# Kernel tuning notes

Measured on AMD Instinct MI355X. Metric: run time of the kernel, lower is better.

## Reference

```python
import math
import jax, jax.numpy as jnp
from jax import lax
import numpy as np

D_MODEL = 1024
BATCH = 4
SEQ = 4096
DEPTH = 1

PLE_DIM = 256
DN_HEADS = 8
DN_DK = 128
DN_DV = 128
DN_CONV = 4
DN_CHUNK = 64
DN_QK_W = DN_HEADS * DN_DK
DN_V_W = DN_HEADS * DN_DV
DN_CONV_CH = 2 * DN_QK_W + DN_V_W
MLA_HEADS = 8
MLA_Q_LORA = 384
MLA_KV_LORA = 256
MLA_NOPE = 128
MLA_ROPE = 64
MLA_V = 128
MLA_V_W = MLA_HEADS * MLA_V
ROPE_BASE = 10000.0
Q_BLOCK = 128
FFN_HIDDEN = -(-8 * D_MODEL // (3 * 256)) * 256
DEEPNORM_ALPHA = (2.0 * DEPTH) ** 0.25
DEEPNORM_BETA = (8.0 * DEPTH) ** -0.25
IN_SIZES = (DN_CONV_CH, DN_V_W, DN_HEADS, DN_HEADS, MLA_Q_LORA, MLA_KV_LORA, MLA_ROPE, D_MODEL, D_MODEL)
D_IN = sum(IN_SIZES)
SPLIT_IDX = tuple(int(v) for v in np.cumsum(IN_SIZES)[:-1])
NEG_BIG = -1e30


def layer_norm(t, g, b, eps=1e-5):
    tf = t.astype(jnp.float32)
    mu = jnp.mean(tf, axis=-1, keepdims=True)
    var = jnp.mean(jnp.square(tf - mu), axis=-1, keepdims=True)
    return ((tf - mu) * lax.rsqrt(var + eps) * g.astype(jnp.float32) + b.astype(jnp.float32)).astype(t.dtype)


def rms_norm(t, w, eps=1e-6):
    tf = t.astype(jnp.float32)
    return tf * lax.rsqrt(jnp.mean(jnp.square(tf), axis=-1, keepdims=True) + eps) * w.astype(jnp.float32)


def l2_normalize(t, eps=1e-6):
    tf = t.astype(jnp.float32)
    return tf * lax.rsqrt(jnp.sum(jnp.square(tf), axis=-1, keepdims=True) + eps)


def rope_tables(positions):
    inv_freq = ROPE_BASE ** (-jnp.arange(0, MLA_ROPE, 2, dtype=jnp.float32) / MLA_ROPE)
    ang = positions.astype(jnp.float32)[..., None] * inv_freq
    return jnp.cos(ang), jnp.sin(ang)


def apply_rope(t, cos, sin):
    t1, t2 = jnp.split(t.astype(jnp.float32), 2, axis=-1)
    return jnp.concatenate([t1 * cos - t2 * sin, t2 * cos + t1 * sin], axis=-1)


def causal_depthwise_conv(t, w):
    width, ch = w.shape
    return lax.conv_general_dilated(t, w[:, None, :].astype(t.dtype), window_strides=(1,), padding=[(width - 1, 0)], dimension_numbers=('NWC', 'WIO', 'NWC'), feature_group_count=ch)


def gated_delta_rule(q, k, v, beta, g):
    b, s, h, dk = q.shape
    dv = v.shape[-1]
    c = DN_CHUNK
    n = s // c

    def chunk(t):
        return jnp.swapaxes(t.reshape((b, n, c) + t.shape[2:]), 2, 3)

    q, k, v, beta, g = (chunk(t) for t in (q, k, v, beta, g))
    g = jnp.cumsum(g, axis=-1)
    tril = jnp.tril(jnp.ones((c, c), dtype=bool))
    strict = jnp.tril(jnp.ones((c, c), dtype=bool), k=-1)
    diff = g[..., :, None] - g[..., None, :]
    decay = jnp.where(tril, jnp.exp(jnp.where(tril, diff, 0.0)), 0.0)
    k_beta = k * beta[..., None]
    l_mat = jnp.where(strict, jnp.einsum('bnhid,bnhjd->bnhij', k_beta, k) * decay, 0.0)
    eye = jnp.eye(c, dtype=q.dtype)
    t_inv = lax.linalg.triangular_solve(eye + l_mat, jnp.broadcast_to(eye, l_mat.shape), left_side=True, lower=True, unit_diagonal=True)
    u = jnp.einsum('bnhij,bnhje->bnhie', t_inv, v * beta[..., None])
    w = jnp.einsum('bnhij,bnhjd->bnhid', t_inv, k_beta * jnp.exp(g)[..., None])
    intra = jnp.where(tril, jnp.einsum('bnhid,bnhjd->bnhij', q, k) * decay, 0.0)
    q_dec = q * jnp.exp(g)[..., None]
    g_last = g[..., -1]
    k_tail = k * jnp.exp(g_last[..., None] - g)[..., None]

    def step(state, xs):
        w_c, u_c, q_c, a_c, kt_c, gl_c = xs
        v_new = u_c - jnp.einsum('bhcd,bhde->bhce', w_c, state)
        o_c = jnp.einsum('bhcd,bhde->bhce', q_c, state) + jnp.einsum('bhij,bhje->bhie', a_c, v_new)
        state = state * jnp.exp(gl_c)[..., None, None] + jnp.einsum('bhcd,bhce->bhde', kt_c, v_new)
        return state, o_c

    xs = tuple(jnp.moveaxis(t, 1, 0) for t in (w, u, q_dec, intra, k_tail, g_last))
    state0 = jnp.zeros((b, h, dk, dv), q.dtype)
    _, o = lax.scan(step, state0, xs)
    return jnp.transpose(o, (1, 0, 3, 2, 4)).reshape(b, s, h, dv)


def mla_attention(q_lat, q_rope, c_kv, k_rope):
    b, s, h, c = q_lat.shape
    nblk = s // Q_BLOCK
    scale = (MLA_NOPE + MLA_ROPE) ** -0.5
    ckv = c_kv.astype(jnp.float32)
    kr = k_rope.astype(jnp.float32)
    key_idx = jnp.arange(s)

    def blocks(t):
        return jnp.swapaxes(t.reshape((b, nblk, Q_BLOCK) + t.shape[2:]), 0, 1)

    def one_block(args):
        ql, qr, blk = args
        sc = (jnp.einsum('bqhc,bkc->bhqk', ql, ckv) + jnp.einsum('bqhr,bkr->bhqk', qr, kr)) * scale
        q_idx = blk * Q_BLOCK + jnp.arange(Q_BLOCK)
        sc = jnp.where(key_idx[None, :] <= q_idx[:, None], sc, NEG_BIG)
        pr = jax.nn.softmax(sc, axis=-1)
        return jnp.einsum('bhqk,bkc->bqhc', pr, ckv)

    out = lax.map(one_block, (blocks(q_lat.astype(jnp.float32)), blocks(q_rope.astype(jnp.float32)), jnp.arange(nblk)))
    return jnp.swapaxes(out, 0, 1).reshape(b, s, h, c)


def setup_inputs(seed: int = 0) -> dict:
    key = jax.random.key(seed)
    ks = jax.random.split(key, 32)

    def nrm(k, shape, scale):
        return jax.random.normal(k, shape, jnp.float32) * scale

    x = nrm(ks[0], (BATCH, SEQ, D_MODEL), 1.0)
    p = nrm(ks[1], (DEPTH, BATCH, SEQ, PLE_DIM), 1.0)
    positions = jax.random.randint(ks[2], (BATCH, 1), 0, 1024, dtype=jnp.int32) + jnp.arange(SEQ, dtype=jnp.int32)[None, :]
    w_in = nrm(ks[3], (DEPTH, D_MODEL, D_IN), D_MODEL ** -0.5)
    conv_w = nrm(ks[4], (DEPTH, DN_CONV, DN_CONV_CH), DN_CONV ** -0.5)
    dn_a_log = jnp.log(jax.random.uniform(ks[5], (DEPTH, DN_HEADS), jnp.float32, 1.0, 16.0))
    dt = jnp.exp(jax.random.uniform(ks[6], (DEPTH, DN_HEADS), jnp.float32, math.log(1e-3), math.log(1e-1)))
    dn_dt_bias = dt + jnp.log(-jnp.expm1(-dt))
    dn_norm_w = 1.0 + nrm(ks[7], (DEPTH, DN_DV), 0.01)
    q_norm_w = 1.0 + nrm(ks[8], (DEPTH, MLA_Q_LORA), 0.01)
    w_uq = nrm(ks[9], (DEPTH, MLA_Q_LORA, MLA_HEADS, MLA_NOPE + MLA_ROPE), MLA_Q_LORA ** -0.5)
    kv_norm_w = 1.0 + nrm(ks[10], (DEPTH, MLA_KV_LORA), 0.01)
    w_uk = nrm(ks[11], (DEPTH, MLA_KV_LORA, MLA_HEADS, MLA_NOPE), MLA_KV_LORA ** -0.5)
    w_uv = nrm(ks[12], (DEPTH, MLA_KV_LORA, MLA_HEADS, MLA_V), MLA_KV_LORA ** -0.5)
    w_br_dn = nrm(ks[13], (DEPTH, DN_V_W, D_MODEL), DN_V_W ** -0.5)
    w_br_mla = nrm(ks[14], (DEPTH, MLA_V_W, D_MODEL), MLA_V_W ** -0.5)
    w_o = nrm(ks[15], (DEPTH, D_MODEL, D_MODEL), D_MODEL ** -0.5 * DEEPNORM_BETA)
    ln1_g = 1.0 + nrm(ks[16], (DEPTH, D_MODEL), 0.01)
    ln1_b = nrm(ks[17], (DEPTH, D_MODEL), 0.01)
    w_ffn_in = nrm(ks[18], (DEPTH, D_MODEL, 2 * FFN_HIDDEN), D_MODEL ** -0.5)
    w_ffn_out = nrm(ks[19], (DEPTH, FFN_HIDDEN, D_MODEL), FFN_HIDDEN ** -0.5 * DEEPNORM_BETA)
    w_ple = nrm(ks[20], (DEPTH, PLE_DIM, D_MODEL), PLE_DIM ** -0.5 * DEEPNORM_BETA)
    w_ple_gate = nrm(ks[21], (DEPTH, D_MODEL, D_MODEL), D_MODEL ** -0.5)
    ln2_g = 1.0 + nrm(ks[22], (DEPTH, D_MODEL), 0.01)
    ln2_b = nrm(ks[23], (DEPTH, D_MODEL), 0.01)
    return {'x': x, 'p': p, 'positions': positions, 'w_in': w_in, 'conv_w': conv_w, 'dn_a_log': dn_a_log, 'dn_dt_bias': dn_dt_bias, 'dn_norm_w': dn_norm_w, 'q_norm_w': q_norm_w, 'w_uq': w_uq, 'kv_norm_w': kv_norm_w, 'w_uk': w_uk, 'w_uv': w_uv, 'w_br_dn': w_br_dn, 'w_br_mla': w_br_mla, 'w_o': w_o, 'ln1_g': ln1_g, 'ln1_b': ln1_b, 'w_ffn_in': w_ffn_in, 'w_ffn_out': w_ffn_out, 'w_ple': w_ple, 'w_ple_gate': w_ple_gate, 'ln2_g': ln2_g, 'ln2_b': ln2_b}


def reference(x, p, positions, w_in, conv_w, dn_a_log, dn_dt_bias, dn_norm_w, q_norm_w, w_uq, kv_norm_w, w_uk, w_uv, w_br_dn, w_br_mla, w_o, ln1_g, ln1_b, w_ffn_in, w_ffn_out, w_ple, w_ple_gate, ln2_g, ln2_b):
    b, s, _ = x.shape
    cos, sin = rope_tables(positions)
    h = x
    for i in range(DEPTH):
        proj = h @ w_in[i]
        qkv, z, b_raw, a_raw, cq, ckv, kr, gate_dn, gate_mla = jnp.split(proj, SPLIT_IDX, axis=-1)

        qkv = jax.nn.silu(causal_depthwise_conv(qkv, conv_w[i]))
        dq, dk, dv = jnp.split(qkv, [DN_QK_W, 2 * DN_QK_W], axis=-1)
        dq = l2_normalize(dq.reshape(b, s, DN_HEADS, DN_DK)) * (DN_DK ** -0.5)
        dk = l2_normalize(dk.reshape(b, s, DN_HEADS, DN_DK))
        dv = dv.reshape(b, s, DN_HEADS, DN_DV).astype(jnp.float32)
        beta = jax.nn.sigmoid(b_raw.astype(jnp.float32))
        g = -jnp.exp(dn_a_log[i].astype(jnp.float32)) * jax.nn.softplus(a_raw.astype(jnp.float32) + dn_dt_bias[i].astype(jnp.float32))
        o_dn = gated_delta_rule(dq, dk, dv, beta, g)
        o_dn = rms_norm(o_dn, dn_norm_w[i]) * jax.nn.silu(z.reshape(b, s, DN_HEADS, DN_DV).astype(jnp.float32))
        y_dn = o_dn.reshape(b, s, DN_V_W).astype(h.dtype) @ w_br_dn[i]

        c_q = rms_norm(cq, q_norm_w[i]).astype(h.dtype)
        q_full = jnp.einsum('bsc,chd->bshd', c_q, w_uq[i])
        q_nope, q_rope = jnp.split(q_full, [MLA_NOPE], axis=-1)
        q_rope = apply_rope(q_rope, cos[:, :, None, :], sin[:, :, None, :])
        c_kv = rms_norm(ckv, kv_norm_w[i])
        k_rope = apply_rope(kr, cos, sin)
        q_lat = jnp.einsum('bshd,chd->bshc', q_nope.astype(jnp.float32), w_uk[i].astype(jnp.float32))
        out_lat = mla_attention(q_lat, q_rope, c_kv, k_rope)
        o_mla = jnp.einsum('bshc,chd->bshd', out_lat, w_uv[i].astype(jnp.float32))
        y_mla = o_mla.reshape(b, s, MLA_V_W).astype(h.dtype) @ w_br_mla[i]

        mixed = jax.nn.sigmoid(gate_dn) * y_dn + jax.nn.sigmoid(gate_mla) * y_mla
        h = layer_norm(DEEPNORM_ALPHA * h + mixed @ w_o[i], ln1_g[i], ln1_b[i])

        gt, up = jnp.split(h @ w_ffn_in[i], 2, axis=-1)
        ffn = (jax.nn.silu(gt) * up) @ w_ffn_out[i]
        ple = jax.nn.sigmoid(h @ w_ple_gate[i]) * (p[i] @ w_ple[i])
        h = layer_norm(DEEPNORM_ALPHA * h + ffn + ple, ln2_g[i], ln2_b[i])
    return h
```

## Files before the change

### kernel.hip

```cpp
#include <hip/hip_runtime.h>
#include <hip/hip_cooperative_groups.h>
#include <cstdint>
#include <cstdio>
namespace cg = cooperative_groups;

#define DI __device__ __forceinline__
typedef unsigned short bf16_t;
typedef short bf16x8 __attribute__((ext_vector_type(8)));
typedef float f32x4 __attribute__((ext_vector_type(4)));
typedef float f32x2 __attribute__((ext_vector_type(2)));
typedef unsigned u32x4 __attribute__((ext_vector_type(4)));
typedef unsigned u32x2 __attribute__((ext_vector_type(2)));

#ifndef NLAUNCH
#define NLAUNCH 1
#endif

constexpr int Bn = 4, S = 4096, D = 1024, M = Bn * S;
constexpr int NA = 3840, NB = 3072, NIN = NA + NB;
constexpr int FF = 2816;
constexpr int NTHREADS = 512, NWAVES = 8;
constexpr int LDS_BYTES = 147456;
constexpr float ALPHA = 1.189207115002721f;
constexpr float C2 = 0.07216878364870322f * 1.4426950408889634f;

constexpr size_t MiB = 1u << 20;
constexpr size_t W_IN = 0, W_UQ = W_IN + (size_t)NIN * 1024 * 2, W_UKV = W_UQ + (size_t)1536 * 384 * 2, W_BRDN = W_UKV + (size_t)2048 * 256 * 2,
                 W_BRMLA = W_BRDN + 2 * MiB, W_O = W_BRMLA + 3 * MiB, W_FFNIN = W_O + 2 * MiB, W_FFNOUT = W_FFNIN + (size_t)5632 * 1024 * 2,
                 W_PG = W_FFNOUT + (size_t)1024 * FF * 2, W_PLE = W_PG + 2 * MiB, W_END = W_PLE + (size_t)1024 * 256 * 2;
static_assert(W_END <= 41 * MiB + 768 * 1024, "weights");
constexpr size_t O_BAR = 41 * MiB + 768 * 1024;
constexpr size_t O_AB = 42 * MiB, O_EGL = O_AB, O_BETA = 43 * MiB, O_GG = 43 * MiB + MiB / 2, O_CQ = 44 * MiB, O_PB = O_CQ, O_CKV = 56 * MiB, O_KR = 64 * MiB;
constexpr size_t ARENA = 66 * MiB;
constexpr size_t O_PROJA = ARENA, O_DV = 224 * MiB;
constexpr size_t O_WT = ARENA, O_INTRA = ARENA + 32 * MiB, O_Q = ARENA + 44 * MiB, O_KN = ARENA + 92 * MiB, O_V = ARENA + 124 * MiB;
constexpr size_t O_Z = ARENA, O_GD = O_KN, O_GM = O_V;
constexpr size_t O_H1 = ARENA, O_H1B = ARENA + 64 * MiB, O_ACT = ARENA + 96 * MiB;
static_assert(O_V + 32 * MiB <= O_DV && O_PROJA + 120 * MiB <= O_DV && O_ACT + 88 * MiB <= 256 * MiB && O_DV + 32 * MiB <= 256 * MiB, "ws map");

struct Params {
    const float* x; const float* p; const int* pos; const float* w_in; const float* conv_w; const float* a_log; const float* dt_bias; const float* dn_norm_w;
    const float* q_norm_w; const float* w_uq; const float* kv_norm_w; const float* w_uk; const float* w_uv; const float* w_br_dn; const float* w_br_mla; const float* w_o;
    const float* ln1_g; const float* ln1_b; const float* w_ffn_in; const float* w_ffn_out; const float* w_ple; const float* w_ple_gate; const float* ln2_g; const float* ln2_b;
    float* out; unsigned char* ws; int ph_lo, ph_hi;
};

DI unsigned f2bf(float f) { unsigned u = __float_as_uint(f); return (u + 0x7fffu + ((u >> 16) & 1u)) >> 16; }
DI unsigned pk2(float lo, float hi) { return f2bf(lo) | (f2bf(hi) << 16); }
DI float bflo(unsigned u) { return __uint_as_float(u << 16); }
DI float bfhi(unsigned u) { return __uint_as_float(u & 0xffff0000u); }
DI float bf2f(bf16_t b) { return __uint_as_float(((unsigned)b) << 16); }
DI float sigm(float x) { return 1.f / (1.f + __expf(-x)); }
DI float silu(float x) { return x / (1.f + __expf(-x)); }
DI float wave_sum(float v) {
#pragma unroll
    for (int o = 1; o < 64; o <<= 1) v += __shfl_xor(v, o);
    return v;
}
DI float wave_max(float v) {
#pragma unroll
    for (int o = 1; o < 64; o <<= 1) v = fmaxf(v, __shfl_xor(v, o));
    return v;
}
DI void st4(bf16_t* p, f32x4 v) { u32x2 w; w.x = pk2(v[0], v[1]); w.y = pk2(v[2], v[3]); *(u32x2*)p = w; }
DI f32x4 ld4(const bf16_t* p) { const u32x2 w = *(const u32x2*)p; return (f32x4){bflo(w.x), bfhi(w.x), bflo(w.y), bfhi(w.y)}; }
DI void rope_cs(int pos, int i, float& c, float& s) {
    const float inv = exp2f(-(float)i * (13.287712379549449f / 32.f));
    const float ang = (float)pos * inv;
    const double a = (double)ang; const double k = rint(a * 0.15915494309189535); const float r = (float)(a - k * 6.283185307179586);
    c = __cosf(r); s = __sinf(r);
}

DI void transpose_item(const float* __restrict__ W, int K, int ldw, bf16_t* __restrict__ WT, int mode, int it, int lane, unsigned char* lds_) {
    typedef __attribute__((address_space(3))) float lfloat;
    lfloat* scr = (lfloat*)((__attribute__((address_space(3))) unsigned char*)lds_ + (threadIdx.x >> 6) * 8448);
    const int nkb = K / 64;
    {
        const int nb = it / nkb, kb = it % nkb, n = nb * 32 + (lane & 31), k0 = kb * 64;
        int sc = n;
        if (mode == 1) { if (n < 3072) sc = n; else if (n < 3792) sc = n + 1024; else if (n < 3840) sc = -1; else { const int nn = n - 3840; sc = nn < 1024 ? nn + 3072 : nn + 3792; } }
        else if (mode == 6) { sc = n < 1024 ? n + 3072 : n + 3792; }
        else if (mode == 3) { const int t = n >> 8, w = n & 255; sc = w < 128 ? 128 * t + w : 2816 + 128 * t + (w - 128); }
        else if (mode == 4) { const int h = n / 192, d = n % 192; if (d >= 128) { const int r = d - 128; sc = h * 192 + 128 + (r >> 1) + 32 * (r & 1); } }
        int kr = k0; if (mode == 5) { const int hh = kb / 3, part = kb % 3; kr = hh * 128 + part * 64; if (part == 2) sc = -1; }
#pragma unroll 16
        for (int i = 0; i < 32; ++i) { const int kk = 2 * i + (lane >> 5); scr[kk * 33 + (lane & 31)] = sc >= 0 ? W[(size_t)(kr + kk) * ldw + sc] : 0.f; }
        asm volatile("s_waitcnt lgkmcnt(0)" ::: "memory");
        const int c = lane & 7;
#pragma unroll
        for (int j = 0; j < 4; ++j) { const int nn = (lane >> 3) + 8 * j; const lfloat* s = scr + (8 * c) * 33 + nn;
            u32x4 o; o.x = pk2(s[0 * 33], s[1 * 33]); o.y = pk2(s[2 * 33], s[3 * 33]); o.z = pk2(s[4 * 33], s[5 * 33]); o.w = pk2(s[6 * 33], s[7 * 33]);
            *(u32x4*)(WT + (size_t)(nb * 32 + nn) * K + k0 + 8 * c) = o; }
        asm volatile("s_waitcnt lgkmcnt(0)" ::: "memory");
    }
}
DI void transpose_mat(const float* __restrict__ W, int K, int ldw, bf16_t* __restrict__ WT, int nrows, int mode, int gw, int ngw, int lane, unsigned char* lds_) {
    const int nitems = (nrows / 32) * (K / 64);
    for (int it = gw; it < nitems; it += ngw) transpose_item(W, K, ldw, WT, mode, it, lane, lds_);
}
DI void transpose_rest(const Params& P, int gw, int ngw, int lane, unsigned char* lds_) {
    unsigned char* ws = P.ws;
// ... 271 lines not shown
    const size_t rowb = (size_t)b * S;
    {
        {
            const int q0 = qb * 256, NT = (q0 + 256) / 64;
            const int qrow = q0 + 32 * w + r32;
            bf16x8 qf[12];
            { const bf16_t* qp = Qg + (rowb + qrow) * 1536 + h * 192 + 8 * hi;
#pragma unroll
              for (int ks = 0; ks < 12; ++ks) qf[ks] = *(const bf16x8*)(qp + 16 * ks);
              const int ps = P.pos[rowb + qrow];
#pragma unroll
              for (int ks = 8; ks < 12; ++ks) { u32x4 u = __builtin_bit_cast(u32x4, qf[ks]);
#pragma unroll
                  for (int pj = 0; pj < 4; ++pj) { float c, s; rope_cs(ps, 8 * (ks - 8) + 4 * hi + pj, c, s); const unsigned w = u[pj]; const float t1 = bflo(w), t2 = bfhi(w); u[pj] = pk2(t1 * c - t2 * s, t2 * c + t1 * s); }
                  qf[ks] = __builtin_bit_cast(bf16x8, u); } }
            const bf16_t* kn_src = KN + (rowb + (tid >> 4)) * 1024 + h * 128 + (tid & 15) * 8;
            const bf16_t* kr_src = KR + (rowb + (tid >> 3)) * 64 + (tid & 7) * 8;
            const bf16_t* v_src = V + (rowb + (tid >> 4)) * 1024 + h * 128 + (tid & 15) * 8;
            const int kdst = (tid >> 4) * KP + (tid & 15) * 16, krdst = (tid >> 3) * KP + 256 + (tid & 7) * 16, vdst = (tid >> 4) * VP + (tid & 15) * 16;
            u32x4 st0, st1, st2, st3, st4_;
#define LOADT(kt) do { const size_t o_ = (size_t)(kt) * 64; st0 = *(const u32x4*)(kn_src + o_ * 1024); st1 = *(const u32x4*)(kn_src + (o_ + 32) * 1024); st2 = *(const u32x4*)(kr_src + o_ * 64); \
                       st3 = *(const u32x4*)(v_src + o_ * 1024); st4_ = *(const u32x4*)(v_src + (o_ + 32) * 1024); } while (0)
#define STORET(buf) do { lptr kb_ = lds + (buf) * KBUF; lptr vb_ = lds + 2 * KBUF + (buf) * VBUF; *(LAS u32x4*)(kb_ + kdst) = st0; *(LAS u32x4*)(kb_ + kdst + 32 * KP) = st1; *(LAS u32x4*)(kb_ + krdst) = st2; \
                         *(LAS u32x4*)(vb_ + vdst) = st3; *(LAS u32x4*)(vb_ + vdst + 32 * VP) = st4_; } while (0)
            __syncthreads();
            LOADT(0); STORET(0);
            __syncthreads();
            f32x16 o[4];
#pragma unroll
            for (int d = 0; d < 4; ++d)
#pragma unroll
                for (int i = 0; i < 16; ++i) o[d][i] = 0.f;
            float m_run = -1e30f, l_run = 0.f;
            for (int kt = 0; kt < NT; ++kt) {
                const int buf = kt & 1;
                if (kt + 1 < NT) LOADT(kt + 1);
                if (64 * kt <= q0 + 32 * w + 31) {
                    lptr kb = lds + buf * KBUF + r32 * KP + hi * 16;
                    f32x16 s0, s1;
#pragma unroll
                    for (int i = 0; i < 16; ++i) { s0[i] = 0.f; s1[i] = 0.f; }
#pragma unroll
                    for (int ks = 0; ks < 12; ++ks) { const bf16x8 a0 = *(const LAS bf16x8*)(kb + ks * 32), a1 = *(const LAS bf16x8*)(kb + 32 * KP + ks * 32);
                        s0 = MFMA32(a0, qf[ks], s0); s1 = MFMA32(a1, qf[ks], s1); }
                    if (64 * kt + 63 > q0 + 32 * w) {
                        const int kv0 = 64 * kt + 4 * hi;
#pragma unroll
                        for (int i = 0; i < 16; ++i) { const int kv = kv0 + (i & 3) + 8 * (i >> 2); if (kv > qrow) s0[i] = -1e30f; if (kv + 32 > qrow) s1[i] = -1e30f; }
                    }
                    float mx = fmaxf(s0[0], s1[0]);
#pragma unroll
                    for (int i = 1; i < 16; ++i) mx = fmaxf(mx, fmaxf(s0[i], s1[i]));
                    mx = fmaxf(mx, __shfl_xor(mx, 32));
                    const float m_new = fmaxf(m_run, mx), al = __builtin_amdgcn_exp2f(m_run - m_new); m_run = m_new;
                    float ps = 0.f;
#pragma unroll
                    for (int i = 0; i < 16; ++i) { s0[i] = __builtin_amdgcn_exp2f(s0[i] - m_new); s1[i] = __builtin_amdgcn_exp2f(s1[i] - m_new); ps += s0[i] + s1[i]; }
                    l_run = l_run * al + ps;
#pragma unroll
                    for (int d = 0; d < 4; ++d) o[d] = o[d] * al;
                    bf16x8 pf[4]; pf[0] = pack8(s0, 0); pf[1] = pack8(s0, 8); pf[2] = pack8(s1, 0); pf[3] = pack8(s1, 8);
                    lptr vb = lds + 2 * KBUF + buf * VBUF + (4 * hi + ((lane & 15) >> 2)) * VP + (((lane >> 4) & 1) * 16 + (lane & 3) * 4) * 2;
#pragma unroll
                    for (int s = 0; s < 4; ++s)
#pragma unroll
                        for (int d = 0; d < 4; ++d) { const s16x4 lo = vtr(vb + s * 16 * VP + d * 64), hh = vtr(vb + (s * 16 + 8) * VP + d * 64);
                            const bf16x8 a = __builtin_shufflevector(lo, hh, 0, 1, 2, 3, 4, 5, 6, 7); o[d] = MFMA32(a, pf[s], o[d]); }
                }
                if (kt + 1 < NT) STORET(buf ^ 1);
                __syncthreads();
            }
#undef LOADT
#undef STORET
            l_run += __shfl_xor(l_run, 32);
            const float il = 1.f / l_run;
            bf16_t* op = Qg + (rowb + qrow) * 1536 + h * 192 + 4 * hi;
#pragma unroll
            for (int d = 0; d < 4; ++d)
#pragma unroll
                for (int g = 0; g < 4; ++g) st4(op + 32 * d + 8 * g, (f32x4){o[d][4 * g], o[d][4 * g + 1], o[d][4 * g + 2], o[d][4 * g + 3]} * il);
        }
    }
}

DI void attn_queue(const Params& P, unsigned char* lds_, unsigned* qcnt) {
    LAS int* slot = (LAS int*)((lptr)lds_ + 147392);
    const int myx = blockIdx.x & 7;
    for (int qq = 0; qq < 8; ++qq) {
        const int x = (myx + qq) & 7;
        for (;;) {
            __syncthreads();
            if (threadIdx.x == 0) *slot = (int)__hip_atomic_fetch_add(qcnt + 64 * x, 1u, __ATOMIC_RELAXED, __HIP_MEMORY_SCOPE_AGENT);
            __syncthreads();
            const int k = *slot;
            if (k >= 64) break;
            attn_unit(P, lds_, 4 * x + (k & 3), 15 - (k >> 2));
        }
    }
}

#define LFENCE() asm volatile("s_waitcnt lgkmcnt(0)" ::: "memory")
DI int crow(int r, int hi) { return (r & 3) + 8 * (r >> 2) + 4 * hi; }
DI unsigned char* rawp(unsigned char* basep, size_t m0, int h, int o) { return basep + (m0 + (size_t)(o >> 8)) * 2048 + h * 256 + (o & 255); }
DI void store_raw(unsigned char* p, const f32x16& x) { *(u32x4*)p = __builtin_bit_cast(u32x4, pack8(x, 0)); *(u32x4*)(p + 16) = __builtin_bit_cast(u32x4, pack8(x, 8)); }
DI void delta_A(const Params& P, unsigned char* lds_, int gw, int ngw, int lane, int wid) {
    unsigned char* ws = P.ws;
    lptr base = (lptr)lds_ + wid * 18432;
    LAS float* Lm = (LAS float*)base;
    LAS float* gc = (LAS float*)(base + 17408); LAS float* bu = gc + 64; LAS float* bw = bu + 64; LAS float* tl = bw + 64;
    bf16_t* DQ = (bf16_t*)P.out; const bf16_t* DK = DQ + (size_t)M * 1024; const bf16_t* DV = (const bf16_t*)(ws + O_DV);
    const float* BETA = (const float*)(ws + O_BETA); const float* GG = (const float*)(ws + O_GG); float* EGL = (float*)(ws + O_EGL);
    for (int ch = gw; ch < 2048; ch += ngw) {
        asm volatile("" : "+v"(lane));
        const int r32 = lane & 31, hi = lane >> 5;
// ... 85 lines not shown
#pragma unroll
                for (int s = 0; s < 4; ++s) if (ib == 1 || s < 2) x = MFMA32(Tu[ib == 0 ? s : 2 + s], vf[s], x);
                store_raw(rawp(ws + O_DV, m0, h, (eb * 2 + ib) * 2048 + lane * 32), x); }
        }
        LFENCE();
#pragma unroll 4
        for (int it = 0; it < 16; ++it) { const int idx = it * 64 + lane, row = idx >> 4, c16 = idx & 15;
            *(LAS u32x4*)(base + row * 272 + c16 * 16) = *(const u32x4*)(DK + (m0 + row) * 1024 + h * 128 + c16 * 8); }
        LFENCE();
#pragma unroll 1
        for (int dkb = 0; dkb < 4; ++dkb) {
            bf16x8 kf[4];
#pragma unroll
            for (int s = 0; s < 4; ++s) { const s16x4 lo = vtr(vb + 16 * s * 272 + dkb * 64), hh = vtr(vb + (16 * s + 4) * 272 + dkb * 64); kf[s] = __builtin_shufflevector(lo, hh, 0, 1, 2, 3, 4, 5, 6, 7); }
#pragma unroll
            for (int ib = 0; ib < 2; ++ib) { f32x16 x;
#pragma unroll
                for (int i = 0; i < 16; ++i) x[i] = 0.f;
#pragma unroll
                for (int s = 0; s < 4; ++s) if (ib == 1 || s < 2) x = MFMA32(kf[s], Tw[ib == 0 ? s : 2 + s], x);
                store_raw(ws + O_WT + (size_t)ch * 16384 + (dkb * 2 + ib) * 2048 + lane * 32, x); }
#pragma unroll
            for (int ib = 0; ib < 2; ++ib) { f32x16 x;
#pragma unroll
                for (int i = 0; i < 16; ++i) x[i] = 0.f;
                const unsigned tb = f2bf(ib ? tli1 : tli);
#pragma unroll
                for (int t = 0; t < 2; ++t) { const int rel = r32 - 16 * t - 8 * hi;
                    u32x4 d; d.x = (rel == 0 ? tb : 0u) | (rel == 1 ? tb << 16 : 0u); d.y = (rel == 2 ? tb : 0u) | (rel == 3 ? tb << 16 : 0u);
                    d.z = (rel == 4 ? tb : 0u) | (rel == 5 ? tb << 16 : 0u); d.w = (rel == 6 ? tb : 0u) | (rel == 7 ? tb << 16 : 0u);
                    x = MFMA32(__builtin_bit_cast(bf16x8, d), kf[2 * ib + t], x); }
                store_raw(rawp((unsigned char*)DQ + (size_t)M * 2048, m0, h, (ib * 4 + dkb) * 2048 + lane * 32), x); }
        }
        LFENCE();
#pragma unroll 4
        for (int it = 0; it < 16; ++it) { const int idx = it * 64 + lane, row = idx >> 4, c16 = idx & 15;
            *(LAS u32x4*)(base + row * 272 + c16 * 16) = *(const u32x4*)(DQ + (m0 + row) * 1024 + h * 128 + c16 * 8); }
        asm volatile("s_waitcnt vmcnt(0) lgkmcnt(0)" ::: "memory");
#pragma unroll
        for (int blk = 0; blk < 8; ++blk) { const int dkb = blk >> 1, ib = blk & 1; const float e = ib ? eg1 : eg0;
            lptr qp = base + (32 * ib + r32) * 272 + (32 * dkb + 4 * hi) * 2;
            u32x2 q0 = *(const LAS u32x2*)qp, q1 = *(const LAS u32x2*)(qp + 16), q2 = *(const LAS u32x2*)(qp + 32), q3 = *(const LAS u32x2*)(qp + 48);
            u32x4 lo, hh;
            lo.x = pk2(bflo(q0.x) * e, bfhi(q0.x) * e); lo.y = pk2(bflo(q0.y) * e, bfhi(q0.y) * e); lo.z = pk2(bflo(q1.x) * e, bfhi(q1.x) * e); lo.w = pk2(bflo(q1.y) * e, bfhi(q1.y) * e);
            hh.x = pk2(bflo(q2.x) * e, bfhi(q2.x) * e); hh.y = pk2(bflo(q2.y) * e, bfhi(q2.y) * e); hh.z = pk2(bflo(q3.x) * e, bfhi(q3.x) * e); hh.w = pk2(bflo(q3.y) * e, bfhi(q3.y) * e);
            const int o = blk * 2048 + lane * 32;
            unsigned char* dst = (unsigned char*)DQ + (m0 + (o >> 8)) * 2048 + h * 256 + (o & 255);
            *(u32x4*)dst = lo; *(u32x4*)(dst + 16) = hh; }
    }
}
DI void unpack16(f32x16& x, const unsigned char* p) { const u32x4 a = *(const u32x4*)p, b = *(const u32x4*)(p + 16);
    x[0] = bflo(a.x); x[1] = bfhi(a.x); x[2] = bflo(a.y); x[3] = bfhi(a.y); x[4] = bflo(a.z); x[5] = bfhi(a.z); x[6] = bflo(a.w); x[7] = bfhi(a.w);
    x[8] = bflo(b.x); x[9] = bfhi(b.x); x[10] = bflo(b.y); x[11] = bfhi(b.y); x[12] = bflo(b.z); x[13] = bfhi(b.z); x[14] = bflo(b.w); x[15] = bfhi(b.w); }
DI void delta_B2(const Params& P, unsigned char* lds_, int bh) {
    lptr lds = (lptr)lds_;
    constexpr int BUF = 55296;
    unsigned char* ws = P.ws;
    const int tid = threadIdx.x, lane = tid & 63, wid = __builtin_amdgcn_readfirstlane(tid >> 6);
    const int b = bh >> 3, h = bh & 7;
    unsigned char* dq = (unsigned char*)P.out; unsigned char* dk = dq + (size_t)M * 2048; unsigned char* dv = ws + O_DV;
    __syncthreads();
    if (wid >= 4) {
        const int tl = tid - 256;
        u32x4 ra[14], rb[14];
#define DB_LD(n, r) do { const int ch_ = (b * 64 + (n)) * 8 + h; const size_t m0_ = (size_t)b * S + 64 * (n); \
        _Pragma("unroll") for (int j = 0; j < 14; ++j) { const int idx = tl + 256 * j; if (j < 13 || tl < 128) { const unsigned char* s_; \
            if (j < 4) s_ = ws + O_WT + (size_t)ch_ * 16384 + idx * 16; \
            else if (j < 8) s_ = rawp(dq, m0_, h, (idx - 1024) * 16); \
            else if (j < 12) s_ = rawp(dk, m0_, h, (idx - 2048) * 16); \
            else s_ = ws + O_INTRA + (size_t)ch_ * 6144 + (idx - 3072) * 16; \
            r[j] = *(const u32x4*)s_; } } } while (0)
#define DB_ST(bufi, r) do { _Pragma("unroll") for (int j = 0; j < 14; ++j) { const int idx = tl + 256 * j; if (j < 13 || tl < 128) *(LAS u32x4*)(lds + (bufi) * BUF + idx * 16) = r[j]; } } while (0)
        DB_LD(0, ra); DB_LD(1, rb); DB_ST(0, ra); DB_LD(2, ra);
        __syncthreads();
        for (int n = 0; n < 64; n += 2) {
            DB_ST(1, rb); if (n + 3 < 64) DB_LD(n + 3, rb);
            __syncthreads();
            if (n + 2 < 64) { DB_ST(0, ra); if (n + 4 < 64) DB_LD(n + 4, ra); }
            __syncthreads();
        }
#undef DB_LD
#undef DB_ST
    } else {
        const int eb = wid;
        const float* EGL = (const float*)(ws + O_EGL);
        f32x16 St[4];
#pragma unroll
        for (int d = 0; d < 4; ++d)
#pragma unroll
            for (int i = 0; i < 16; ++i) St[d][i] = 0.f;
        u32x4 up[4];
        { unsigned char* u0 = rawp(dv, (size_t)b * S, h, (eb * 2) * 2048 + lane * 32), *u1 = rawp(dv, (size_t)b * S, h, (eb * 2 + 1) * 2048 + lane * 32);
          up[0] = *(const u32x4*)u0; up[1] = *(const u32x4*)(u0 + 16); up[2] = *(const u32x4*)u1; up[3] = *(const u32x4*)(u1 + 16); }
        __syncthreads();
        for (int n = 0; n < 64; ++n) {
            const int ch = (b * 64 + n) * 8 + h; const size_t m0 = (size_t)b * S + 64 * n;
            lptr bf = lds + (n & 1) * BUF + lane * 32;
            const float eg = EGL[ch];
            f32x16 vn[2], ob[2];
#pragma unroll
            for (int ib = 0; ib < 2; ++ib) { const u32x4 a = up[2 * ib], c = up[2 * ib + 1];
                vn[ib][0] = bflo(a.x); vn[ib][1] = bfhi(a.x); vn[ib][2] = bflo(a.y); vn[ib][3] = bfhi(a.y); vn[ib][4] = bflo(a.z); vn[ib][5] = bfhi(a.z); vn[ib][6] = bflo(a.w); vn[ib][7] = bfhi(a.w);
                vn[ib][8] = bflo(c.x); vn[ib][9] = bfhi(c.x); vn[ib][10] = bflo(c.y); vn[ib][11] = bfhi(c.y); vn[ib][12] = bflo(c.z); vn[ib][13] = bfhi(c.z); vn[ib][14] = bflo(c.w); vn[ib][15] = bfhi(c.w); }
            unsigned char* o0 = rawp(dv, m0, h, (eb * 2) * 2048 + lane * 32); unsigned char* o1 = rawp(dv, m0, h, (eb * 2 + 1) * 2048 + lane * 32);
            if (n + 1 < 64) { const unsigned char* u0 = rawp(dv, m0 + 64, h, (eb * 2) * 2048 + lane * 32); const unsigned char* u1 = rawp(dv, m0 + 64, h, (eb * 2 + 1) * 2048 + lane * 32);
                up[0] = *(const u32x4*)u0; up[1] = *(const u32x4*)(u0 + 16); up[2] = *(const u32x4*)u1; up[3] = *(const u32x4*)(u1 + 16); }
            bf16x8 Spk[8];
#pragma unroll
            for (int s = 0; s < 8; ++s) Spk[s] = pack8(St[s >> 1], 8 * (s & 1));
#pragma unroll
            for (int i = 0; i < 16; ++i) { ob[0][i] = 0.f; ob[1][i] = 0.f; }
#pragma unroll
            for (int s = 0; s < 8; ++s)
#pragma unroll
                for (int ib = 0; ib < 2; ++ib) { const int o = ((s >> 1) * 2 + ib) * 2048 + 16 * (s & 1);
                    vn[ib] = MFMA32(*(const LAS bf16x8*)(bf + o), Spk[s], vn[ib]);
                    ob[ib] = MFMA32(*(const LAS bf16x8*)(bf + 16384 + o), Spk[s], ob[ib]); }
            bf16x8 vpk[2][2];
#pragma unroll
            for (int ib = 0; ib < 2; ++ib) { vpk[ib][0] = pack8(vn[ib], 0); vpk[ib][1] = pack8(vn[ib], 8); }
#pragma unroll
            for (int t = 0; t < 2; ++t) {
                ob[0] = MFMA32(*(const LAS bf16x8*)(bf + 49152 + 0 * 2048 + 16 * t), vpk[0][t], ob[0]);
                ob[1] = MFMA32(*(const LAS bf16x8*)(bf + 49152 + 1 * 2048 + 16 * t), vpk[0][t], ob[1]);
                ob[1] = MFMA32(*(const LAS bf16x8*)(bf + 49152 + 2 * 2048 + 16 * t), vpk[1][t], ob[1]);
            }
            store_raw(o0, ob[0]); store_raw(o1, ob[1]);
#pragma unroll
            for (int dkb = 0; dkb < 4; ++dkb) { St[dkb] = St[dkb] * eg;
#pragma unroll
                for (int s = 0; s < 4; ++s) St[dkb] = MFMA32(*(const LAS bf16x8*)(bf + 32768 + ((s >> 1) * 4 + dkb) * 2048 + 16 * (s & 1)), vpk[s >> 1][s & 1], St[dkb]); }
            __syncthreads();
        }
    }
    __syncthreads();
}

DI void p9_normgate(const Params& P, int gw, int ngw, int lane) {
    unsigned char* ws = P.ws;
    const bf16_t* Z = (const bf16_t*)(ws + O_Z); bf16_t* OG = (bf16_t*)P.out + (size_t)M * 1024;
    const int r32 = lane & 31, hi = lane >> 5;
    for (int ch = gw; ch < 2048; ch += ngw) {
        const int h = ch & 7, bn = ch >> 3, b = bn >> 6, n = bn & 63; const size_t m0 = (size_t)b * S + 64 * n;
#pragma unroll 1
        for (int ib = 0; ib < 2; ++ib) {
            f32x16 o[4]; float ss[16];
#pragma unroll
            for (int eb = 0; eb < 4; ++eb) unpack16(o[eb], rawp(ws + O_DV, m0, h, (eb * 2 + ib) * 2048 + lane * 32));
#pragma unroll
            for (int r = 0; r < 16; ++r) { float s = o[0][r] * o[0][r] + o[1][r] * o[1][r] + o[2][r] * o[2][r] + o[3][r] * o[3][r];
                s += __shfl_xor(s, 1); s += __shfl_xor(s, 2); s += __shfl_xor(s, 4); s += __shfl_xor(s, 8); s += __shfl_xor(s, 16);
                ss[r] = rsqrtf(s * (1.f / 128.f) + 1e-6f); }
            const size_t rb_ = (m0 + 32 * ib + 4 * hi) * 1024 + h * 128 + r32;
#pragma unroll
            for (int eb = 0; eb < 4; ++eb) { const float w = P.dn_norm_w[32 * eb + r32];
                const bf16_t* zp = Z + rb_ + 32 * eb; bf16_t* op = OG + rb_ + 32 * eb;
#pragma unroll
                for (int g = 0; g < 4; ++g) {
#pragma unroll
                    for (int q = 0; q < 4; ++q) { const int r = 4 * g + q; op[(8 * g + q) * 1024] = (bf16_t)f2bf(o[eb][r] * ss[r] * w * silu(bf2f(zp[(8 * g + q) * 1024]))); }
                    asm volatile("" ::: "memory");
                } }
        }
    }
}
DI void ln_rows(const float* __restrict__ in, float* __restrict__ outf, bf16_t* __restrict__ outb, const float* g, const float* bta, int gw, int ngw, int lane) {
    for (int m = gw; m < M; m += ngw) {
        const f32x4* xr = (const f32x4*)(in + (size_t)m * D) + lane;
        f32x4 v[4]; float s = 0.f;
#pragma unroll
        for (int j = 0; j < 4; ++j) { v[j] = xr[64 * j]; s += (v[j][0] + v[j][1]) + (v[j][2] + v[j][3]); }
        const float mean = wave_sum(s) * (1.f / D); float s2 = 0.f;
#pragma unroll
        for (int j = 0; j < 4; ++j) { v[j] = v[j] - mean; s2 += (v[j][0] * v[j][0] + v[j][1] * v[j][1]) + (v[j][2] * v[j][2] + v[j][3] * v[j][3]); }
        const float rstd = rsqrtf(wave_sum(s2) * (1.f / D) + 1e-5f);
#pragma unroll
        for (int j = 0; j < 4; ++j) { const int c = 4 * lane + 256 * j; const f32x4 gg = *(const f32x4*)(g + c), bb = *(const f32x4*)(bta + c); const f32x4 o = v[j] * rstd * gg + bb;
            *(f32x4*)(outf + (size_t)m * D + c) = o; if (outb) st4(outb + (size_t)m * D + c, o); }
    }
}

DI void grid_barrier(unsigned* cnt, unsigned& k, unsigned G) {
    asm volatile("s_waitcnt vmcnt(0) lgkmcnt(0)" ::: "memory");
    __syncthreads();
    if (threadIdx.x == 0) {
        __builtin_amdgcn_fence(__ATOMIC_RELEASE, "agent");
        asm volatile("s_waitcnt vmcnt(0)" ::: "memory");
        __hip_atomic_fetch_add(cnt, 1u, __ATOMIC_RELAXED, __HIP_MEMORY_SCOPE_AGENT);
        const unsigned target = (k + 1u) * G;
        while (__hip_atomic_load(cnt, __ATOMIC_RELAXED, __HIP_MEMORY_SCOPE_AGENT) < target) __builtin_amdgcn_s_sleep(1);
        __builtin_amdgcn_fence(__ATOMIC_ACQUIRE, "agent");
        asm volatile("s_waitcnt vmcnt(0)" ::: "memory");
    }
    ++k;
    __syncthreads();
}

constexpr int NPH = 13;
__global__ void __launch_bounds__(NTHREADS, 2) mega(Params P) {
    extern __shared__ __attribute__((aligned(16))) unsigned char lds[];
    cg::grid_group grid = cg::this_grid();
    const int tid = threadIdx.x, lane = tid & 63, wid = tid >> 6;
    const int gw = blockIdx.x * NWAVES + wid, ngw = gridDim.x * NWAVES;
    const size_t gt = (size_t)blockIdx.x * NTHREADS + tid, ngt = (size_t)gridDim.x * NTHREADS;
    unsigned char* ws = P.ws;
    bf16_t* WIN = (bf16_t*)(ws + W_IN);
    bf16_t* XB = (bf16_t*)P.out;
    unsigned* barcnt = (unsigned*)(ws + O_BAR); unsigned bark = 0;
#define PH_BEGIN(k) if (P.ph_lo <= (k) && (k) < P.ph_hi) {
#define PH_END(k) if ((k) + 1 < P.ph_hi) { if (P.ph_hi > 1000) grid.sync(); else grid_barrier(barcnt, bark, gridDim.x); } }
    PH_BEGIN(0) {
            cvt_rows(P.x, XB, (size_t)M * D / 8, gt, ngt);
            transpose_mat(P.w_in, 1024, 6864, WIN, NA, 1, gw, ngw, lane, lds);
        } PH_END(0)
    PH_BEGIN(1) { EpiProjA E{(bf16_t*)(ws + O_PROJA), (float*)(ws + O_AB)}; gemm_run(lds, XB, 1024, WIN, 1024, M, NA, 1024, E); } PH_END(1)
    PH_BEGIN(2) { p2_tokens(P, gw, ngw, lane);
            __syncthreads();
            transpose_rest(P, gw, ngw, lane, lds);
        } PH_END(2)
    PH_BEGIN(3) { delta_A(P, lds, gw, ngw, lane, wid);
                  __syncthreads();
                  { EpiQ E{(bf16_t*)(ws + O_Q)}; gemm_run(lds, (const bf16_t*)(ws + O_CQ), 384, (const bf16_t*)(ws + W_UQ), 384, M, 1536, 384, E); }
                  { EpiKV E{(bf16_t*)(ws + O_KN), (bf16_t*)(ws + O_V)}; gemm_run(lds, (const bf16_t*)(ws + O_CKV), 256, (const bf16_t*)(ws + W_UKV), 256, M, 2048, 256, E); } } PH_END(3)
    PH_BEGIN(4) {
        unsigned* ctl = (unsigned*)(ws + O_BAR);
        if (blockIdx.x < 32) { for (int u = blockIdx.x; u < 32; u += gridDim.x) delta_B2(P, lds, u);
            if (tid == 0) { asm volatile("s_waitcnt vmcnt(0)" ::: "memory"); __hip_atomic_fetch_add(ctl + 64 * 9, gridDim.x < 32 ? 32u / gridDim.x : 1u, __ATOMIC_RELEASE, __HIP_MEMORY_SCOPE_AGENT); } }
        attn_queue(P, lds, ctl + 64);
        if (tid == 0) { const unsigned want = gridDim.x < 32 ? (32u / gridDim.x) * gridDim.x : 32u; while (__hip_atomic_load(ctl + 64 * 9, __ATOMIC_RELAXED, __HIP_MEMORY_SCOPE_AGENT) < want) __builtin_amdgcn_s_sleep(2); }
        __syncthreads();
        cvt_rows(P.x, XB, (size_t)M * D / 8, gt, ngt);
    } PH_END(4)
    PH_BEGIN(5) { EpiZG E{(bf16_t*)(ws + O_Z), (bf16_t*)(ws + O_GD), (bf16_t*)(ws + O_GM)}; gemm_run(lds, XB, 1024, WIN + (size_t)NA * 1024, 1024, M, NB, 1024, E); } PH_END(5)
    PH_BEGIN(6) p9_normgate(P, gw, ngw, lane); PH_END(6)
    PH_BEGIN(7) { { EpiYdn E{(bf16_t*)(ws + O_GD)}; gemm_run(lds, (const bf16_t*)P.out + (size_t)M * 1024, 1024, (const bf16_t*)(ws + W_BRDN), 1024, M, 1024, 1024, E); }
                  asm volatile("s_waitcnt vmcnt(0)" ::: "memory");
                  { EpiYmla E{(const bf16_t*)(ws + O_GD), (bf16_t*)(ws + O_GM)}; gemm_run(lds, (const bf16_t*)(ws + O_Q), 1536, (const bf16_t*)(ws + W_BRMLA), 1536, M, 1024, 1536, E); } } PH_END(7)
    PH_BEGIN(8) { EpiWo E{P.x, P.out}; gemm_run(lds, (const bf16_t*)(ws + O_GM), 1024, (const bf16_t*)(ws + W_O), 1024, M, 1024, 1024, E); } PH_END(8)
    PH_BEGIN(9) { ln_rows(P.out, (float*)(ws + O_H1), (bf16_t*)(ws + O_H1B), P.ln1_g, P.ln1_b, gw, ngw, lane);
                  cvt_rows(P.p, (bf16_t*)(ws + O_PB), (size_t)M * 256 / 8, gt, ngt); } PH_END(9)
    PH_BEGIN(10) { { EpiFfnIn E{(bf16_t*)(ws + O_ACT)}; gemm_run(lds, (const bf16_t*)(ws + O_H1B), 1024, (const bf16_t*)(ws + W_FFNIN), 1024, M, 5632, 1024, E); }
                   { EpiSg E{(bf16_t*)P.out}; gemm_run(lds, (const bf16_t*)(ws + O_H1B), 1024, (const bf16_t*)(ws + W_PG), 1024, M, 1024, 1024, E); }
                   { EpiStore E{(bf16_t*)P.out + (size_t)M * 1024, 1024}; gemm_run(lds, (const bf16_t*)(ws + O_PB), 256, (const bf16_t*)(ws + W_PLE), 256, M, 1024, 256, E); } } PH_END(10)
    PH_BEGIN(11) { EpiFfnOut E{(float*)(ws + O_H1), (const bf16_t*)P.out, (const bf16_t*)P.out + (size_t)M * 1024}; gemm_run(lds, (const bf16_t*)(ws + O_ACT), FF, (const bf16_t*)(ws + W_FFNOUT), FF, M, 1024, FF, E); } PH_END(11)
    PH_BEGIN(12) ln_rows((const float*)(ws + O_H1), P.out, nullptr, P.ln2_g, P.ln2_b, gw, ngw, lane); PH_END(12)
}

extern "C" void kernel_launch(void* const* d_in, const int* in_sizes, int n_in, void* d_out, int out_size, void* d_ws, size_t ws_size, hipStream_t stream) {
    static int grid = 0;
    if (grid == 0) {
        int dev = 0, cus = 0, per_cu = 0;
        (void)hipGetDevice(&dev);
        (void)hipDeviceGetAttribute(&cus, hipDeviceAttributeMultiprocessorCount, dev);
        (void)hipFuncSetAttribute((const void*)mega, hipFuncAttributeMaxDynamicSharedMemorySize, LDS_BYTES);
        (void)hipOccupancyMaxActiveBlocksPerMultiprocessor(&per_cu, (const void*)mega, NTHREADS, LDS_BYTES);
        if (per_cu < 1) per_cu = 1;
        grid = cus * per_cu;
        if (ws_size < 256 * MiB) { fprintf(stderr, "workspace too small: %zu\n", ws_size); grid = -1; }
    }
    if (grid < 0) return;
    (void)hipMemsetAsync((unsigned char*)d_ws + O_BAR, 0, 4096, stream);
    Params P{};
    const float** pf = (const float**)&P;
    for (int i = 0; i < 24; ++i) pf[i] = (const float*)d_in[i];
    P.out = (float*)d_out; P.ws = (unsigned char*)d_ws;
#if NLAUNCH == 1
    P.ph_lo = 0; P.ph_hi = NPH;
    { void* args[] = {&P}; hipError_t e = hipLaunchCooperativeKernel((const void*)mega, dim3(grid), dim3(NTHREADS), args, LDS_BYTES, stream);
      if (e != hipSuccess) fprintf(stderr, "cooperative launch failed: %s\n", hipGetErrorString(e)); }
#else
    for (int ph = 0; ph < NPH; ++ph) { P.ph_lo = ph; P.ph_hi = ph + 1; void* args[] = {&P};
        hipError_t e = hipLaunchCooperativeKernel((const void*)mega, dim3(grid), dim3(NTHREADS), args, LDS_BYTES, stream);
        if (e != hipSuccess) { fprintf(stderr, "cooperative launch failed: %s\n", hipGetErrorString(e)); break; } }
#endif
}
```

Baseline: 1.631 ms.

## Use hierarchical per-XCD grid barrier, lazy softmax rescale, LDS-staged normgate, cheaper barriers

Replaces the flat atomic grid barrier with a two-level barrier. Blocks first arrive on a per-XCD counter, and one representative per XCD then syncs on a top-level counter, which cuts contention on a single atomic. It also skips the online-softmax rescale of o and l when no lane's running max changed. It replaces __syncthreads with a lighter lgkmcnt-only barrier in the DeltaNet loop and stages the normgate output through LDS so Z and the output are read and written as coalesced 16-byte vectors. It also switches bf16 packing to the hardware convert builtin. The new barrier adds timeout and spin-cap complexity, and its per-XCD counts are discovered at runtime, which brings correctness risk.

```diff
diff --git a/kernel.hip b/kernel.hip
--- a/kernel.hip
+++ b/kernel.hip
@@ -20,7 +20,7 @@
 constexpr int NA = 3840, NB = 3072, NIN = NA + NB;
 constexpr int FF = 2816;
 constexpr int NTHREADS = 512, NWAVES = 8;
-constexpr int LDS_BYTES = 147456;
+constexpr int LDS_BYTES = 147456 + 64;
 constexpr float ALPHA = 1.189207115002721f;
 constexpr float C2 = 0.07216878364870322f * 1.4426950408889634f;
 
@@ -46,7 +46,8 @@
 };
 
 DI unsigned f2bf(float f) { unsigned u = __float_as_uint(f); return (u + 0x7fffu + ((u >> 16) & 1u)) >> 16; }
-DI unsigned pk2(float lo, float hi) { return f2bf(lo) | (f2bf(hi) << 16); }
+typedef __bf16 bf16x2_t __attribute__((ext_vector_type(2)));
+DI unsigned pk2(float lo, float hi) { const f32x2 v = {lo, hi}; return __builtin_bit_cast(unsigned, __builtin_convertvector(v, bf16x2_t)); }
 DI float bflo(unsigned u) { return __uint_as_float(u << 16); }
 DI float bfhi(unsigned u) { return __uint_as_float(u & 0xffff0000u); }
 DI float bf2f(bf16_t b) { return __uint_as_float(((unsigned)b) << 16); }
@@ -424,14 +425,19 @@
 #pragma unroll
                     for (int i = 1; i < 16; ++i) mx = fmaxf(mx, fmaxf(s0[i], s1[i]));
                     mx = fmaxf(mx, __shfl_xor(mx, 32));
-                    const float m_new = fmaxf(m_run, mx), al = __builtin_amdgcn_exp2f(m_run - m_new); m_run = m_new;
+                    const float m_new = fmaxf(m_run, mx);
+                    if (__builtin_amdgcn_ballot_w64(m_new > m_run) != 0ull) {
+                        const float al = __builtin_amdgcn_exp2f(m_run - m_new); l_run *= al;
+#pragma unroll
+                        for (int d = 0; d < 4; ++d) o[d] = o[d] * al;
+                    }
+                    m_run = m_new;
                     float ps = 0.f;
 #pragma unroll
                     for (int i = 0; i < 16; ++i) { s0[i] = __builtin_amdgcn_exp2f(s0[i] - m_new); s1[i] = __builtin_amdgcn_exp2f(s1[i] - m_new); ps += s0[i] + s1[i]; }
-                    l_run = l_run * al + ps;
-#pragma unroll
-                    for (int d = 0; d < 4; ++d) o[d] = o[d] * al;
+                    l_run += ps;
                     bf16x8 pf[4]; pf[0] = pack8(s0, 0); pf[1] = pack8(s0, 8); pf[2] = pack8(s1, 0); pf[3] = pack8(s1, 8);
+                    __builtin_amdgcn_sched_barrier(0);
                     lptr vb = lds + 2 * KBUF + buf * VBUF + (4 * hi + ((lane & 15) >> 2)) * VP + (((lane >> 4) & 1) * 16 + (lane & 3) * 4) * 2;
 #pragma unroll
                     for (int s = 0; s < 4; ++s)
@@ -623,6 +629,7 @@
 DI void unpack16(f32x16& x, const unsigned char* p) { const u32x4 a = *(const u32x4*)p, b = *(const u32x4*)(p + 16);
     x[0] = bflo(a.x); x[1] = bfhi(a.x); x[2] = bflo(a.y); x[3] = bfhi(a.y); x[4] = bflo(a.z); x[5] = bfhi(a.z); x[6] = bflo(a.w); x[7] = bfhi(a.w);
     x[8] = bflo(b.x); x[9] = bfhi(b.x); x[10] = bflo(b.y); x[11] = bfhi(b.y); x[12] = bflo(b.z); x[13] = bfhi(b.z); x[14] = bflo(b.w); x[15] = bfhi(b.w); }
+#define RAWBAR() do { asm volatile("s_waitcnt lgkmcnt(0)" ::: "memory"); __builtin_amdgcn_s_barrier(); asm volatile("" ::: "memory"); } while (0)
 DI void delta_B2(const Params& P, unsigned char* lds_, int bh) {
     lptr lds = (lptr)lds_;
     constexpr int BUF = 55296;
@@ -646,9 +653,9 @@
         __syncthreads();
         for (int n = 0; n < 64; n += 2) {
             DB_ST(1, rb); if (n + 3 < 64) DB_LD(n + 3, rb);
-            __syncthreads();
+            RAWBAR();
             if (n + 2 < 64) { DB_ST(0, ra); if (n + 4 < 64) DB_LD(n + 4, ra); }
-            __syncthreads();
+            RAWBAR();
         }
 #undef DB_LD
 #undef DB_ST
@@ -701,18 +708,20 @@
             for (int dkb = 0; dkb < 4; ++dkb) { St[dkb] = St[dkb] * eg;
 #pragma unroll
                 for (int s = 0; s < 4; ++s) St[dkb] = MFMA32(*(const LAS bf16x8*)(bf + 32768 + ((s >> 1) * 4 + dkb) * 2048 + 16 * (s & 1)), vpk[s >> 1][s & 1], St[dkb]); }
-            __syncthreads();
+            RAWBAR();
         }
     }
     __syncthreads();
 }
 
-DI void p9_normgate(const Params& P, int gw, int ngw, int lane) {
+DI void p9_normgate(const Params& P, unsigned char* lds_, int gw, int ngw, int lane, int wid) {
     unsigned char* ws = P.ws;
+    lptr tile = (lptr)lds_ + wid * 18432;
     const bf16_t* Z = (const bf16_t*)(ws + O_Z); bf16_t* OG = (bf16_t*)P.out + (size_t)M * 1024;
     const int r32 = lane & 31, hi = lane >> 5;
     for (int ch = gw; ch < 2048; ch += ngw) {
         const int h = ch & 7, bn = ch >> 3, b = bn >> 6, n = bn & 63; const size_t m0 = (size_t)b * S + 64 * n;
+        LFENCE();
 #pragma unroll 1
         for (int ib = 0; ib < 2; ++ib) {
             f32x16 o[4]; float ss[16];
@@ -722,17 +731,20 @@
             for (int r = 0; r < 16; ++r) { float s = o[0][r] * o[0][r] + o[1][r] * o[1][r] + o[2][r] * o[2][r] + o[3][r] * o[3][r];
                 s += __shfl_xor(s, 1); s += __shfl_xor(s, 2); s += __shfl_xor(s, 4); s += __shfl_xor(s, 8); s += __shfl_xor(s, 16);
                 ss[r] = rsqrtf(s * (1.f / 128.f) + 1e-6f); }
-            const size_t rb_ = (m0 + 32 * ib + 4 * hi) * 1024 + h * 128 + r32;
 #pragma unroll
             for (int eb = 0; eb < 4; ++eb) { const float w = P.dn_norm_w[32 * eb + r32];
-                const bf16_t* zp = Z + rb_ + 32 * eb; bf16_t* op = OG + rb_ + 32 * eb;
-#pragma unroll
-                for (int g = 0; g < 4; ++g) {
-#pragma unroll
-                    for (int q = 0; q < 4; ++q) { const int r = 4 * g + q; op[(8 * g + q) * 1024] = (bf16_t)f2bf(o[eb][r] * ss[r] * w * silu(bf2f(zp[(8 * g + q) * 1024]))); }
-                    asm volatile("" ::: "memory");
-                } }
-        }
+                lptr tp = tile + (32 * ib + 4 * hi) * 272 + (32 * eb + r32) * 2;
+#pragma unroll
+                for (int r = 0; r < 16; ++r) *(LAS bf16_t*)(tp + ((r & 3) + 8 * (r >> 2)) * 272) = (bf16_t)f2bf(o[eb][r] * ss[r] * w); }
+        }
+        LFENCE();
+#pragma unroll 4
+        for (int it = 0; it < 16; ++it) { const int idx = it * 64 + lane, row = idx >> 4, c16 = idx & 15;
+            const size_t off = (m0 + row) * 1024 + h * 128 + c16 * 8;
+            const u32x4 v = *(const LAS u32x4*)(tile + row * 272 + c16 * 16), z = *(const u32x4*)(Z + off);
+            u32x4 o; o.x = pk2(bflo(v.x) * silu(bflo(z.x)), bfhi(v.x) * silu(bfhi(z.x))); o.y = pk2(bflo(v.y) * silu(bflo(z.y)), bfhi(v.y) * silu(bfhi(z.y)));
+            o.z = pk2(bflo(v.z) * silu(bflo(z.z)), bfhi(v.z) * silu(bfhi(z.z))); o.w = pk2(bflo(v.w) * silu(bflo(z.w)), bfhi(v.w) * silu(bfhi(z.w)));
+            *(u32x4*)(OG + off) = o; }
     }
 }
 DI void ln_rows(const float* __restrict__ in, float* __restrict__ outf, bf16_t* __restrict__ outb, const float* g, const float* bta, int gw, int ngw, int lane) {
@@ -751,19 +763,64 @@
     }
 }
 
-DI void grid_barrier(unsigned* cnt, unsigned& k, unsigned G) {
+#define XB_TMO      128
+#define XB_XCNT(j)  (256  + 64 * (j))
+#define XB_XSUB(j)  (1280 + 64 * (j))
+#define XB_XGEN(j)  (2304 + 64 * (j))
+#define XB_TOP      3328
+#define XB_TOPGEN   3392
+#define XCD_BAR_WORDS 3456
+#define XB_SPIN_CAP (1u << 22)
+DI unsigned xb_ld(unsigned* p)              { return __hip_atomic_load(p, __ATOMIC_RELAXED, __HIP_MEMORY_SCOPE_AGENT); }
+DI unsigned xb_add(unsigned* p, unsigned v) { return __hip_atomic_fetch_add(p, v, __ATOMIC_RELAXED, __HIP_MEMORY_SCOPE_AGENT); }
+DI unsigned xb_xcc_id() { return (unsigned)__builtin_amdgcn_s_getreg((3 << 11) | 20) & 0xFu; }
+#define XB_SPIN(cond, bar) do { unsigned _sp = 0; while (cond) { __builtin_amdgcn_s_sleep(1); \
+    if ((++_sp & 255u) == 0u) { if (xb_ld(&(bar)[XB_TMO])) break; if (_sp > XB_SPIN_CAP) { atomicAdd(&(bar)[XB_TMO], 1u); break; } } } } while (0)
+struct XcdBarrier { unsigned* bar; unsigned x; volatile LAS unsigned* st; };
+DI XcdBarrier xcd_barrier_post(unsigned* bar, volatile LAS unsigned* st) {
+    XcdBarrier b; b.bar = bar; b.x = xb_xcc_id(); b.st = st;
+    if (threadIdx.x == 0) (void)xb_add(&bar[XB_XCNT(b.x)], 1u);
+    return b;
+}
+DI void xcd_barrier_complete(unsigned* bar, unsigned x, unsigned& nloc, unsigned& nx) {
+    const unsigned G = gridDim.x * gridDim.y * gridDim.z;
+    unsigned sum, cnt, mine, sp = 0u;
+    for (;;) {
+        sum = 0u; cnt = 0u; mine = 0u;
+#pragma unroll
+        for (unsigned j = 0; j < 16; ++j) { const unsigned c = xb_ld(&bar[XB_XCNT(j)]); sum += c; cnt += (c > 0u) ? 1u : 0u; mine = (j == x) ? c : mine; }
+        if (sum == G) break;
+        __builtin_amdgcn_s_sleep(1);
+        if ((++sp & 255u) == 0u) { if (xb_ld(&bar[XB_TMO])) break; if (sp > XB_SPIN_CAP) { atomicAdd(&bar[XB_TMO], 1u); break; } }
+    }
+    nloc = mine > 0u ? mine : 1u; nx = cnt > 0u ? cnt : 1u;
+}
+DI void xcd_barrier(const XcdBarrier& b) {
     asm volatile("s_waitcnt vmcnt(0) lgkmcnt(0)" ::: "memory");
     __syncthreads();
     if (threadIdx.x == 0) {
-        __builtin_amdgcn_fence(__ATOMIC_RELEASE, "agent");
-        asm volatile("s_waitcnt vmcnt(0)" ::: "memory");
-        __hip_atomic_fetch_add(cnt, 1u, __ATOMIC_RELAXED, __HIP_MEMORY_SCOPE_AGENT);
-        const unsigned target = (k + 1u) * G;
-        while (__hip_atomic_load(cnt, __ATOMIC_RELAXED, __HIP_MEMORY_SCOPE_AGENT) < target) __builtin_amdgcn_s_sleep(1);
-        __builtin_amdgcn_fence(__ATOMIC_ACQUIRE, "agent");
-        asm volatile("s_waitcnt vmcnt(0)" ::: "memory");
-    }
-    ++k;
+        unsigned* bar = b.bar;
+        __builtin_amdgcn_s_waitcnt(0);
+        unsigned nloc = b.st[0], nx = b.st[1];
+        if (nloc == 0u) { xcd_barrier_complete(bar, b.x, nloc, nx); b.st[0] = nloc; b.st[1] = nx; }
+        const unsigned old = xb_add(&bar[XB_XSUB(b.x)], 1u);
+        const unsigned gen = old / nloc;
+        if (old + 1u == (gen + 1u) * nloc) {
+            __builtin_amdgcn_fence(__ATOMIC_RELEASE, "agent");
+            asm volatile("s_waitcnt vmcnt(0)" ::: "memory");
+            const unsigned og = xb_add(&bar[XB_TOP], 1u);
+            const unsigned tg = og / nx;
+            if (og + 1u == (tg + 1u) * nx) xb_add(&bar[XB_TOPGEN], 1u);
+            else XB_SPIN(xb_ld(&bar[XB_TOPGEN]) == tg, bar);
+            __builtin_amdgcn_fence(__ATOMIC_ACQUIRE, "agent");
+            xb_add(&bar[XB_XGEN(b.x)], 1u);
+            asm volatile("s_waitcnt vmcnt(0)" ::: "memory");
+        } else {
+            XB_SPIN(xb_ld(&bar[XB_XGEN(b.x)]) == gen, bar);
+            __builtin_amdgcn_fence(__ATOMIC_ACQUIRE, "agent");
+            asm volatile("s_waitcnt vmcnt(0)" ::: "memory");
+        }
+    }
     __syncthreads();
 }
 
@@ -771,15 +828,18 @@
 __global__ void __launch_bounds__(NTHREADS, 2) mega(Params P) {
     extern __shared__ __attribute__((aligned(16))) unsigned char lds[];
     cg::grid_group grid = cg::this_grid();
-    const int tid = threadIdx.x, lane = tid & 63, wid = tid >> 6;
+    const int tid = threadIdx.x, lane = tid & 63, wid = __builtin_amdgcn_readfirstlane(tid >> 6);
     const int gw = blockIdx.x * NWAVES + wid, ngw = gridDim.x * NWAVES;
-    const size_t gt = (size_t)blockIdx.x * NTHREADS + tid, ngt = (size_t)gridDim.x * NTHREADS;
+#define gt ((size_t)blockIdx.x * NTHREADS + threadIdx.x)
+#define ngt ((size_t)gridDim.x * NTHREADS)
     unsigned char* ws = P.ws;
     bf16_t* WIN = (bf16_t*)(ws + W_IN);
     bf16_t* XB = (bf16_t*)P.out;
-    unsigned* barcnt = (unsigned*)(ws + O_BAR); unsigned bark = 0;
+    { volatile LAS unsigned* st_ = (volatile LAS unsigned*)((lptr)lds + 147456); if (tid == 0) { st_[0] = 0u; st_[1] = 0u; } }
+    __syncthreads();
+    const XcdBarrier xbar = xcd_barrier_post((unsigned*)(ws + O_BAR + 4096), (volatile LAS unsigned*)((lptr)lds + 147456));
 #define PH_BEGIN(k) if (P.ph_lo <= (k) && (k) < P.ph_hi) {
-#define PH_END(k) if ((k) + 1 < P.ph_hi) { if (P.ph_hi > 1000) grid.sync(); else grid_barrier(barcnt, bark, gridDim.x); } }
+#define PH_END(k) if ((k) + 1 < P.ph_hi) { if (P.ph_hi > 1000) grid.sync(); else xcd_barrier(xbar); } }
     PH_BEGIN(0) {
             cvt_rows(P.x, XB, (size_t)M * D / 8, gt, ngt);
             transpose_mat(P.w_in, 1024, 6864, WIN, NA, 1, gw, ngw, lane, lds);
@@ -803,7 +863,7 @@
         cvt_rows(P.x, XB, (size_t)M * D / 8, gt, ngt);
     } PH_END(4)
     PH_BEGIN(5) { EpiZG E{(bf16_t*)(ws + O_Z), (bf16_t*)(ws + O_GD), (bf16_t*)(ws + O_GM)}; gemm_run(lds, XB, 1024, WIN + (size_t)NA * 1024, 1024, M, NB, 1024, E); } PH_END(5)
-    PH_BEGIN(6) p9_normgate(P, gw, ngw, lane); PH_END(6)
+    PH_BEGIN(6) p9_normgate(P, lds, gw, ngw, lane, wid); PH_END(6)
     PH_BEGIN(7) { { EpiYdn E{(bf16_t*)(ws + O_GD)}; gemm_run(lds, (const bf16_t*)P.out + (size_t)M * 1024, 1024, (const bf16_t*)(ws + W_BRDN), 1024, M, 1024, 1024, E); }
                   asm volatile("s_waitcnt vmcnt(0)" ::: "memory");
                   { EpiYmla E{(const bf16_t*)(ws + O_GD), (bf16_t*)(ws + O_GM)}; gemm_run(lds, (const bf16_t*)(ws + O_Q), 1536, (const bf16_t*)(ws + W_BRMLA), 1536, M, 1024, 1536, E); } } PH_END(7)
@@ -830,7 +890,7 @@
         if (ws_size < 256 * MiB) { fprintf(stderr, "workspace too small: %zu\n", ws_size); grid = -1; }
     }
     if (grid < 0) return;
-    (void)hipMemsetAsync((unsigned char*)d_ws + O_BAR, 0, 4096, stream);
+    (void)hipMemsetAsync((unsigned char*)d_ws + O_BAR, 0, 4096 + 16384, stream);
     Params P{};
     const float** pf = (const float**)&P;
     for (int i = 0; i < 24; ++i) pf[i] = (const float*)d_in[i];
```

Result: faster. 1.408 ms (-13.7%).
